# Kernel tuning notes

Measured on AMD Instinct MI355X. Metric: run time of the kernel, lower is better.

Reference implementation:

```python
"""One streaming inference step of a hybrid chunk-causal encoder layer stack (DEPTH layers).

Each layer (macaron, pre-RMSNorm, plain residual adds):
  h = x + 1/2 * SwiGLU_1(RMSNorm(x))
  h = h + W_out @ concat[ConvGroup(z), PoolGroup(z)],   z = RMSNorm(h) @ W_in (one combined projection)
  h = h + 1/2 * SwiGLU_2(RMSNorm(h))
followed by one final RMSNorm after the stack.
  ConvGroup (Conformer convolution module, CONV_CH channels): GLU(value, gate) -> causal depthwise
    conv (width 31) -> RMSNorm over channels -> swish -> (shared output projection W_out).
  PoolGroup (multi-scale PoolFormer mixer, POOL_CH channels in 4 groups): trailing mean over 2/4/8/16
    positions (cumulative-sum form) minus the token, per-group linear map, per-channel scale.
16 learned meta tokens are prepended to every new stream (group i) and dropped from the output.

Inputs:
  x_prompt   (BATCH, SEQ, D_MODEL)          first frames of new streams
  x_sample   (DEC_BATCH, DEC_SEQ, D_MODEL)  next frames of running streams
  state_conv (DEPTH, DEC_BATCH, CONV_K-1, CONV_CH)  last 30 depthwise-conv input rows (GLU outputs)
  state_pool (DEPTH, DEC_BATCH, POOL_HIST, POOL_CH) last 15 pooling input rows
  meta_tokens (N_META, D_MODEL) and per-layer weights (leading DEPTH axis), final_norm (D_MODEL)
Output tuple:
  (y_prompt        (BATCH, SEQ, D_MODEL),
   y_sample        (DEC_BATCH, DEC_SEQ, D_MODEL),
   new_conv_prompt (DEPTH, BATCH, CONV_K-1, CONV_CH),
   new_pool_prompt (DEPTH, BATCH, POOL_HIST, POOL_CH),
   new_conv_sample (DEPTH, DEC_BATCH, CONV_K-1, CONV_CH),
   new_pool_sample (DEPTH, DEC_BATCH, POOL_HIST, POOL_CH))
"""
import jax, jax.numpy as jnp
from jax import lax
import numpy as np

D_MODEL = 2048
BATCH = 1
SEQ = 8192
DEPTH = 1
DEC_BATCH = 32
DEC_SEQ = 16

N_META = 16
CONV_CH = D_MODEL // 2
POOL_CH = D_MODEL - CONV_CH
MIX_WIDTH = CONV_CH + POOL_CH
CONV_K = 31
POOL_WINDOWS = (2, 4, 8, 16)
N_POOL_GROUPS = len(POOL_WINDOWS)
POOL_GROUP = POOL_CH // N_POOL_GROUPS
POOL_HIST = max(POOL_WINDOWS) - 1
D_FF = ((8 * D_MODEL // 3 + 255) // 256) * 256
EPS = 1e-6


def rmsnorm(x, g):
    xf = x.astype(jnp.float32)
    y = xf * lax.rsqrt(jnp.mean(xf * xf, axis=-1, keepdims=True) + EPS)
    return (y * g.astype(jnp.float32)).astype(x.dtype)


def swiglu(x, w_gate, w_up, w_down):
    return (jax.nn.silu(x @ w_gate) * (x @ w_up)) @ w_down


def causal_dwconv(u_ext, w, b):
    c = u_ext.shape[-1]
    y = lax.conv_general_dilated(
        u_ext, w[:, None, :].astype(u_ext.dtype), window_strides=(1,), padding='VALID',
        dimension_numbers=('NWC', 'WIO', 'NWC'), feature_group_count=c)
    return y + b.astype(y.dtype)


def multiscale_pool(u_ext, n_hist):
    total = u_ext.shape[1]
    uf = u_ext.astype(jnp.float32)
    cs = jnp.concatenate([jnp.zeros_like(uf[:, :1]), jnp.cumsum(uf, axis=1)], axis=1)
    idx = np.arange(n_hist, total)
    cs_end = cs[:, n_hist + 1:]
    outs = []
    for g, w in enumerate(POOL_WINDOWS):
        lo = np.maximum(idx + 1 - w, 0)
        count = jnp.asarray((idx + 1 - lo).astype(np.float32))[None, :, None]
        sl = slice(g * POOL_GROUP, (g + 1) * POOL_GROUP)
        window_sum = cs_end[:, :, sl] - jnp.take(cs[:, :, sl], jnp.asarray(lo), axis=1)
        outs.append(window_sum / count - uf[:, n_hist:, sl])
    return jnp.stack(outs, axis=2).astype(u_ext.dtype)


def encoder_layer(x, conv_hist, pool_hist,
                  ffn1_norm, ffn1_w_gate, ffn1_w_up, ffn1_w_down,
                  mix_norm, w_in, conv_w, conv_b, conv_norm, pool_w, pool_scale, w_out,
                  ffn2_norm, ffn2_w_gate, ffn2_w_up, ffn2_w_down):
    b, l, _ = x.shape
    h = x + 0.5 * swiglu(rmsnorm(x, ffn1_norm), ffn1_w_gate, ffn1_w_up, ffn1_w_down)
    z = rmsnorm(h, mix_norm) @ w_in
    a = z[..., :CONV_CH]
    gate = z[..., CONV_CH:2 * CONV_CH]
    u_pool = z[..., 2 * CONV_CH:]
    u_conv = a * jax.nn.sigmoid(gate)
    conv_ext = jnp.concatenate([conv_hist.astype(u_conv.dtype), u_conv], axis=1)
    c = jax.nn.silu(rmsnorm(causal_dwconv(conv_ext, conv_w, conv_b), conv_norm))
    pool_ext = jnp.concatenate([pool_hist.astype(u_pool.dtype), u_pool], axis=1)
    p = multiscale_pool(pool_ext, pool_hist.shape[1])
    p = jnp.einsum('blgc,gcd->blgd', p, pool_w).reshape(b, l, POOL_CH) * pool_scale
    h = h + jnp.concatenate([c, p], axis=-1) @ w_out
    h = h + 0.5 * swiglu(rmsnorm(h, ffn2_norm), ffn2_w_gate, ffn2_w_up, ffn2_w_down)
    return h, conv_ext[:, -(CONV_K - 1):], pool_ext[:, -POOL_HIST:]


def setup_inputs(seed: int = 0) -> dict:
    key = jax.random.key(seed)
    ks = jax.random.split(key, 24)

    def nrm(k, shape, fan_in):
        return jax.random.normal(k, shape, jnp.float32) * (fan_in ** -0.5)

    def gain(k, shape):
        return 1.0 + 0.05 * jax.random.normal(k, shape, jnp.float32)

    return {
        'x_prompt': jax.random.normal(ks[0], (BATCH, SEQ, D_MODEL), jnp.float32),
        'x_sample': jax.random.normal(ks[1], (DEC_BATCH, DEC_SEQ, D_MODEL), jnp.float32),
        'state_conv': 0.5 * jax.random.normal(ks[2], (DEPTH, DEC_BATCH, CONV_K - 1, CONV_CH), jnp.float32),
        'state_pool': jax.random.normal(ks[3], (DEPTH, DEC_BATCH, POOL_HIST, POOL_CH), jnp.float32),
        'meta_tokens': jax.random.normal(ks[4], (N_META, D_MODEL), jnp.float32),
        'ffn1_norm': gain(ks[5], (DEPTH, D_MODEL)),
        'ffn1_w_gate': nrm(ks[6], (DEPTH, D_MODEL, D_FF), D_MODEL),
        'ffn1_w_up': nrm(ks[7], (DEPTH, D_MODEL, D_FF), D_MODEL),
        'ffn1_w_down': nrm(ks[8], (DEPTH, D_FF, D_MODEL), D_FF),
        'mix_norm': gain(ks[9], (DEPTH, D_MODEL)),
        'w_in': nrm(ks[10], (DEPTH, D_MODEL, 2 * CONV_CH + POOL_CH), D_MODEL),
        'conv_w': nrm(ks[11], (DEPTH, CONV_K, CONV_CH), CONV_K),
        'conv_b': 0.02 * jax.random.normal(ks[12], (DEPTH, CONV_CH), jnp.float32),
        'conv_norm': gain(ks[13], (DEPTH, CONV_CH)),
        'pool_w': nrm(ks[14], (DEPTH, N_POOL_GROUPS, POOL_GROUP, POOL_GROUP), POOL_GROUP),
        'pool_scale': gain(ks[15], (DEPTH, POOL_CH)),
        'w_out': nrm(ks[16], (DEPTH, MIX_WIDTH, D_MODEL), MIX_WIDTH),
        'ffn2_norm': gain(ks[17], (DEPTH, D_MODEL)),
        'ffn2_w_gate': nrm(ks[18], (DEPTH, D_MODEL, D_FF), D_MODEL),
        'ffn2_w_up': nrm(ks[19], (DEPTH, D_MODEL, D_FF), D_MODEL),
        'ffn2_w_down': nrm(ks[20], (DEPTH, D_FF, D_MODEL), D_FF),
        'final_norm': gain(ks[21], (D_MODEL,)),
    }


def reference(x_prompt, x_sample, state_conv, state_pool, meta_tokens,
              ffn1_norm, ffn1_w_gate, ffn1_w_up, ffn1_w_down,
              mix_norm, w_in, conv_w, conv_b, conv_norm, pool_w, pool_scale, w_out,
              ffn2_norm, ffn2_w_gate, ffn2_w_up, ffn2_w_down, final_norm):
    b_p = x_prompt.shape[0]
    meta = jnp.broadcast_to(meta_tokens.astype(x_prompt.dtype)[None], (b_p, N_META, D_MODEL))
    h_p = jnp.concatenate([meta, x_prompt], axis=1)
    h_s = x_sample
    conv_p_list, pool_p_list, conv_s_list, pool_s_list = [], [], [], []
    for d in range(DEPTH):
        params = (ffn1_norm[d], ffn1_w_gate[d], ffn1_w_up[d], ffn1_w_down[d],
                  mix_norm[d], w_in[d], conv_w[d], conv_b[d], conv_norm[d], pool_w[d], pool_scale[d], w_out[d],
                  ffn2_norm[d], ffn2_w_gate[d], ffn2_w_up[d], ffn2_w_down[d])
        conv_pad = jnp.zeros((b_p, CONV_K - 1, CONV_CH), h_p.dtype)
        pool_none = jnp.zeros((b_p, 0, POOL_CH), h_p.dtype)
        h_p, cp, pp = encoder_layer(h_p, conv_pad, pool_none, *params)
        h_s, cs_, ps_ = encoder_layer(h_s, state_conv[d], state_pool[d], *params)
        conv_p_list.append(cp)
        pool_p_list.append(pp)
        conv_s_list.append(cs_)
        pool_s_list.append(ps_)
    y_prompt = rmsnorm(h_p, final_norm)[:, N_META:]
    y_sample = rmsnorm(h_s, final_norm)
    new_conv_prompt = jnp.stack(conv_p_list, axis=0)
    new_pool_prompt = jnp.stack(pool_p_list, axis=0)
    new_conv_sample = jnp.stack(conv_s_list, axis=0)
    new_pool_sample = jnp.stack(pool_s_list, axis=0)
    return (y_prompt, y_sample, new_conv_prompt, new_pool_prompt, new_conv_sample, new_pool_sample)
```

## Files before the change

### kernel.hip

```cpp
#include <hip/hip_runtime.h>
#include <hip/hip_cooperative_groups.h>
#include <cstdio>
#include <cstdint>
namespace cg = cooperative_groups;

#ifndef MK_MULTI
#define MK_MULTI 0
#endif

#ifndef PROBE_MASK
#define PROBE_MASK 0
#endif
#ifndef PROBE_SYNCS
#define PROBE_SYNCS 0
#endif
#define LAS __attribute__((address_space(3)))
typedef unsigned short bf16_t;
typedef short bf16x8 __attribute__((ext_vector_type(8)));
typedef float f32x4 __attribute__((ext_vector_type(4)));
typedef float f32x2 __attribute__((ext_vector_type(2)));
typedef unsigned u32x4 __attribute__((ext_vector_type(4)));
typedef unsigned u32x2 __attribute__((ext_vector_type(2)));

constexpr int D = 2048, DFF = 5632, CC = 1024;
constexpr int NPROMPT = 8192, NSAMP = 512, NMETA = 16;
constexpr int MR = NPROMPT + NSAMP;
constexpr int MT = MR + NMETA;
constexpr int MPAD = 8960;
constexpr float EPS = 1e-6f;

constexpr size_t O_Y = 0;
constexpr size_t O_NCP = (size_t)MR * D;
constexpr size_t O_NPP = O_NCP + 30 * CC;
constexpr size_t O_NCS = O_NPP + 15 * CC;
constexpr size_t O_NPS = O_NCS + 32 * 30 * CC;

constexpr size_t SZ_W1 = (size_t)2 * DFF * D * 2, SZ_W2 = (size_t)D * DFF * 2;
constexpr size_t WS_W1A = 0;
constexpr size_t WS_W2A = WS_W1A + SZ_W1;
constexpr size_t WS_WIN = WS_W2A + SZ_W2;
constexpr size_t WS_WOUT = WS_WIN + (size_t)3072 * D * 2;
constexpr size_t WS_WP = WS_WOUT + (size_t)D * D * 2;
constexpr size_t WS_W1B = WS_WP + (size_t)4 * 256 * 256 * 2;
constexpr size_t WS_W2B = WS_W1B + SZ_W1;
constexpr size_t WS_XN = WS_W2B + SZ_W2;
constexpr size_t WS_ACT = WS_XN + (size_t)MPAD * D * 2;
constexpr size_t WS_UC = WS_ACT;
constexpr size_t WS_UP = WS_UC + (size_t)MPAD * CC * 4;
constexpr size_t WS_PP = WS_UP + (size_t)MPAD * CC * 4;
constexpr size_t WS_H1 = WS_ACT + (size_t)MPAD * DFF * 2;
constexpr size_t WS_CTL = WS_H1 + (size_t)MPAD * D * 4;
constexpr size_t CTL_BYTES = 16384;
constexpr size_t WS_END = WS_CTL + CTL_BYTES;
static_assert(WS_PP + (size_t)MR * CC * 2 <= WS_H1, "overlay");

constexpr int LDS_BYTES = 147456;
constexpr int LDSCTL_OFF = 131072;

struct Args {
    const float* in[22];
    float* out;
    unsigned char* ws;
    int ph_lo, ph_hi;
};

__device__ __forceinline__ unsigned cvt_pk_bf16(float lo, float hi) { unsigned r; asm volatile("v_cvt_pk_bf16_f32 %0, %1, %2" : "=v"(r) : "v"(lo), "v"(hi)); return r; }
__device__ __forceinline__ float wave_sum(float v) {
#pragma unroll
    for (int o = 1; o < 64; o <<= 1) v += __shfl_xor(v, o);
    return v;
}
__device__ __forceinline__ float sigmoidf_fast(float x) { return __builtin_amdgcn_rcpf(1.0f + __builtin_amdgcn_exp2f(-1.44269504089f * x)); }

__device__ __forceinline__ const float* xrow(const float* xp, const float* xs, const float* meta, int r) {
    if (r < NPROMPT) return xp + (size_t)r * D;
    if (r < MR) return xs + (size_t)(r - NPROMPT) * D;
    if (r < MT) return meta + (size_t)(r - MR) * D;
    return nullptr;
}

namespace pg8 {
constexpr int BM = 256, BK = 64, HALF = 128, HTB = HALF * BK * 2, STAGE_BYTES = 8 * HTB, NXCD = 8, WGM = 8;
__host__ __device__ __forceinline__ int lds_byte(int r, int c) { const int st = (r >> 4) * 2 + (c >> 5), rr = r & 15, cc = c & 31, ob = rr * 64 + cc * 2; return st * 1024 + (ob ^ (((ob >> 9) & 1) << 5)); }
__host__ __device__ __forceinline__ void stage_rc(int b, int& R, int& C) { const int st = b / 1024, sb = b % 1024, swz = sb ^ (((sb >> 9) & 1) << 5); R = (st >> 1) * 16 + swz / 64; C = (st & 1) * 32 + (swz % 64) / 2; }
__host__ __device__ __forceinline__ int perm32(int rho) { const int n = rho >> 4, i = rho & 15; return 8 * (i >> 2) + 4 * n + (i & 3); }

struct Unit { const char* a; const char* b; int pm, pn, nt; };

struct TileOrder {
    const char* A; const char* Bt; size_t a_pm, a_pn, b_pn; int nM, nN, nwg, G, c, nt;
    __device__ void init(const void* A_, const void* Bt_, size_t a_pm_, size_t a_pn_, size_t b_pn_, int nM_, int nN_, int nt_, int G_, int c_) {
        A = (const char*)A_; Bt = (const char*)Bt_; a_pm = a_pm_; a_pn = a_pn_; b_pn = b_pn_; nM = nM_; nN = nN_; nwg = nM * nN; nt = nt_; G = G_; c = c_; }
    __device__ bool next(int i, Unit& u) const {
        const long L = (long)i * G + c; if (L >= nwg) return false;
        int wgid = (int)L; { const int q = nwg / NXCD, r = nwg % NXCD, xcd = wgid % NXCD, off = wgid / NXCD; wgid = (xcd < r ? xcd * (q + 1) : r * (q + 1) + (xcd - r) * q) + off; }
        const int nig = WGM * nN, gid = wgid / nig, fm = gid * WGM, gsz = (nM - fm) < WGM ? (nM - fm) : WGM;
        u.pm = fm + ((wgid % nig) % gsz); u.pn = (wgid % nig) / gsz; u.nt = nt;
        u.a = A + (size_t)u.pm * a_pm + (size_t)u.pn * a_pn; u.b = Bt + (size_t)u.pn * b_pn; return true;
    }
};

struct SplitOrder {
    const char* A; const char* Bt; size_t a_pm, b_pn; int nt, c;
    __device__ bool next(int i, Unit& u) const {
        if (i > 0) return false;
        const int xcd = c & 7, idx = c >> 3; u.pm = 4 * xcd + (idx & 3); u.pn = idx >> 2; u.nt = nt;
        u.a = A + (size_t)u.pm * a_pm; u.b = Bt + (size_t)u.pn * b_pn; return true;
    }
};
struct TailOrder {
    const char* A; const char* Bt; size_t a_pm, b_pn; int npairs, nu, nch, c;
    __device__ bool next(int i, Unit& u) const {
        if (i > 0) return false;
        const int L = (c & 7) * 32 + (c >> 3); if (L >= nu * nch) return false;
        const int t = L % nu, ch = L / nu, base = npairs / nch, rem = npairs % nch;
        const int start = ch * base + (ch < rem ? ch : rem), np = base + (ch < rem ? 1 : 0);
        u.pm = t; u.pn = ch; u.nt = 2 * np;
        u.a = A + (size_t)(32 + (t >> 3)) * a_pm + (size_t)start * 256; u.b = Bt + (size_t)(t & 7) * b_pn + (size_t)start * 256; return true;
    }
};

template <class Epi, class Sched, bool ALIGN_EPI, bool PERM>
__device__ __forceinline__ void gemm_phase(LAS unsigned char* lds, const int lda, const int ldb, const Sched& S, const Epi& E) {
    const int tid = threadIdx.x, wid = __builtin_amdgcn_readfirstlane(tid >> 6), lane = tid & 63, wr = wid >> 2, wc = wid & 3, fr = lane & 15, fq = lane >> 4;
    unsigned voffA[2], voffB[2];
#pragma unroll
    for (int i = 0; i < 2; ++i) { int R, C; stage_rc(tid * 16 + i * 8192, R, C); const int Rb = PERM ? ((R & ~31) + perm32(R & 31)) : R;
        voffA[i] = (unsigned)(R * lda + C) * 2u; voffB[i] = (unsigned)(Rb * ldb + C) * 2u; }
    const size_t kstep = (size_t)(BK * 2);
    const size_t hstepA = (size_t)HALF * lda * 2, hstepB = (size_t)HALF * ldb * 2;
    const unsigned ldsw = (unsigned)wid * 1024u;
    const int aoff = lds_byte(wr * 64 + fr, fq * 8), boff = lds_byte(wc * 32 + fr, fq * 8);
#define PG8_SA(b, h) (((b) * 2 + (h)) * HTB)
#define PG8_SB(b, h) ((4 + (b) * 2 + (h)) * HTB)
#define PG8_STAGE(bufoff, gbase, voff) do { _Pragma("unroll") for (int _i = 0; _i < 2; ++_i) \
        __builtin_amdgcn_global_load_lds((const unsigned*)((const char*)(gbase) + (voff)[_i]), (LAS unsigned*)(lds + (bufoff) + ldsw + _i * 8192), 16, 0, 0); } while (0)
#define PG8_LDA(dst, b, h) do { _Pragma("unroll") for (int m = 0; m < 4; ++m) _Pragma("unroll") for (int k = 0; k < 2; ++k) dst[m][k] = *(const LAS bf16x8*)(lds + PG8_SA(b, h) + aoff + m * 2048 + k * 1024); } while (0)
#define PG8_LDB(dst, b, h) do { _Pragma("unroll") for (int n = 0; n < 2; ++n) _Pragma("unroll") for (int k = 0; k < 2; ++k) dst[n][k] = *(const LAS bf16x8*)(lds + PG8_SB(b, h) + boff + n * 2048 + k * 1024); } while (0)
#define PG8_MMA(ai, bj, At, Bt) do { __builtin_amdgcn_s_setprio(1); _Pragma("unroll") for (int m = 0; m < 4; ++m) _Pragma("unroll") for (int n = 0; n < 2; ++n) _Pragma("unroll") for (int k = 0; k < 2; ++k) \
        acc[ai][bj][m][n] = __builtin_amdgcn_mfma_f32_16x16x32_bf16(Bt[n][k], At[m][k], acc[ai][bj][m][n], 0, 0, 0); __builtin_amdgcn_s_setprio(0); } while (0)
#define PG8_WAIT_V(n) asm volatile("s_waitcnt vmcnt(" #n ")" ::: "memory")
#define PG8_WAIT_L(n) asm volatile("s_waitcnt lgkmcnt(" #n ")" ::: "memory")
#define PG8_BAR __builtin_amdgcn_s_barrier()
#define PG8_SCHED __builtin_amdgcn_sched_barrier(0)
    Unit cur, nxt; int ui = 0;
    if (!S.next(0, cur)) return;
    f32x4 acc[2][2][4][2];
#pragma unroll
    for (int a = 0; a < 2; ++a)
#pragma unroll
        for (int b = 0; b < 2; ++b)
#pragma unroll
            for (int m = 0; m < 4; ++m)
#pragma unroll
                for (int n = 0; n < 2; ++n) acc[a][b][m][n] = (f32x4){0.f, 0.f, 0.f, 0.f};
    bf16x8 At[4][2], B0[2][2], B1[2][2];
    const char* cA = cur.a; const char* cB = cur.b;
    PG8_STAGE(PG8_SB(0, 0), cB, voffB); PG8_STAGE(PG8_SB(0, 1), cB + hstepB, voffB); PG8_STAGE(PG8_SA(0, 0), cA, voffA); PG8_STAGE(PG8_SA(0, 1), cA + hstepA, voffA);
    if (wr == 1) PG8_BAR;
    PG8_WAIT_V(2); PG8_BAR;
    PG8_STAGE(PG8_SB(1, 0), cB + kstep, voffB); PG8_STAGE(PG8_SA(1, 0), cA + kstep, voffA); PG8_STAGE(PG8_SB(1, 1), cB + hstepB + kstep, voffB);
    PG8_WAIT_V(6); PG8_BAR;
    for (;;) {
        const bool has_next = S.next(ui + 1, nxt);
        const char* nA = has_next ? nxt.a : cA; const char* nB = has_next ? nxt.b : cB;
        const int nt = cur.nt;
        for (int t = 0; t < nt; t += 2) {
            const bool last = (t == nt - 2);
            const char* a1 = cA + (size_t)(t + 1) * kstep;
            const char* a2 = last ? nA : cA + (size_t)(t + 2) * kstep; const char* b2 = last ? nB : cB + (size_t)(t + 2) * kstep;
            const char* a3 = a2 + kstep; const char* b3 = b2 + kstep;
            PG8_LDB(B0, 0, 0); PG8_LDB(B1, 0, 1); PG8_SCHED; PG8_LDA(At, 0, 0); PG8_STAGE(PG8_SA(1, 1), a1 + hstepA, voffA);
            PG8_WAIT_V(8); PG8_WAIT_L(0); PG8_BAR; PG8_MMA(0, 0, At, B0); PG8_MMA(0, 1, At, B1); PG8_BAR; PG8_SCHED;
            PG8_LDA(At, 0, 1); PG8_STAGE(PG8_SB(0, 0), b2, voffB); PG8_STAGE(PG8_SB(0, 1), b2 + hstepB, voffB); PG8_STAGE(PG8_SA(0, 0), a2, voffA);
            PG8_WAIT_V(8); PG8_WAIT_L(0); PG8_BAR; PG8_MMA(1, 0, At, B0); PG8_MMA(1, 1, At, B1); PG8_BAR; PG8_SCHED;
            PG8_LDB(B0, 1, 0); PG8_LDB(B1, 1, 1); PG8_SCHED; PG8_LDA(At, 1, 0); PG8_STAGE(PG8_SA(0, 1), a2 + hstepA, voffA);
            PG8_WAIT_V(8); PG8_WAIT_L(0); PG8_BAR; PG8_MMA(0, 0, At, B0); PG8_MMA(0, 1, At, B1); PG8_BAR; PG8_SCHED;
            PG8_LDA(At, 1, 1); PG8_STAGE(PG8_SB(1, 0), b3, voffB); PG8_STAGE(PG8_SB(1, 1), b3 + hstepB, voffB); PG8_STAGE(PG8_SA(1, 0), a3, voffA);
            PG8_WAIT_V(8); PG8_WAIT_L(0); PG8_BAR; PG8_MMA(1, 0, At, B0); PG8_MMA(1, 1, At, B1); PG8_BAR; PG8_SCHED;
        }
        if constexpr (ALIGN_EPI) { if (wr == 0) PG8_BAR; }
        E(acc, cur, wr, wc, fr, fq);
        if (!has_next) break;
#pragma unroll
        for (int a = 0; a < 2; ++a)
#pragma unroll
            for (int b = 0; b < 2; ++b)
#pragma unroll
                for (int m = 0; m < 4; ++m)
#pragma unroll
                    for (int n = 0; n < 2; ++n) acc[a][b][m][n] = (f32x4){0.f, 0.f, 0.f, 0.f};
        cur = nxt; cA = nA; cB = nB; ++ui;
        if constexpr (ALIGN_EPI) { if (wr == 1) PG8_BAR; }
    }
    PG8_WAIT_V(0);
    if constexpr (!ALIGN_EPI) { if (wr == 0) PG8_BAR; }
    PG8_BAR;
#undef PG8_SA
#undef PG8_SB
#undef PG8_STAGE
#undef PG8_LDA
#undef PG8_LDB
#undef PG8_MMA
#undef PG8_WAIT_V
#undef PG8_WAIT_L
#undef PG8_BAR
#undef PG8_SCHED
}
}

struct EpiSwiglu {
    bf16_t* O;
    __device__ __forceinline__ void operator()(const f32x4 (&acc)[2][2][4][2], const pg8::Unit& u, int wr, int wc, int fr, int fq) const {
        const int row0 = u.pm * 256 + wr * 64 + fr, col0 = u.pn * 128 + wc * 32 + 8 * fq;
#pragma unroll
        for (int ai = 0; ai < 2; ++ai)
#pragma unroll
            for (int m = 0; m < 4; ++m) {
                bf16_t* rowp = O + (size_t)(row0 + ai * 128 + m * 16) * DFF + col0;
                float o[8];
#pragma unroll
                for (int n = 0; n < 2; ++n)
#pragma unroll
                    for (int j = 0; j < 4; ++j) { const float g = acc[ai][0][m][n][j], up = acc[ai][1][m][n][j]; o[4 * n + j] = g * sigmoidf_fast(g) * up; }
                u32x4 w; w.x = cvt_pk_bf16(o[0], o[1]); w.y = cvt_pk_bf16(o[2], o[3]); w.z = cvt_pk_bf16(o[4], o[5]); w.w = cvt_pk_bf16(o[6], o[7]);
                *(u32x4*)rowp = w;
            }
    }
};
template <bool XMODE> struct EpiResid {
    const float* base; const float* xs; const float* meta; float* out; float scale;
    __device__ __forceinline__ void operator()(const f32x4 (&acc)[2][2][4][2], const pg8::Unit& u, int wr, int wc, int fr, int fq) const {
        const int row0 = u.pm * 256 + wr * 64 + fr, col0 = u.pn * 256 + wc * 32 + 4 * fq;
#pragma unroll
        for (int ai = 0; ai < 2; ++ai)
#pragma unroll
            for (int m = 0; m < 4; ++m) {
                const int r = row0 + ai * 128 + m * 16;
                const float* bp = XMODE ? xrow(base, xs, meta, r) : base + (size_t)r * D;
                float* op = out + (size_t)r * D + col0;
#pragma unroll
                for (int bj = 0; bj < 2; ++bj)
#pragma unroll
                    for (int n = 0; n < 2; ++n) {
                        f32x4 bv = (f32x4){0.f, 0.f, 0.f, 0.f};
                        if (!XMODE || bp) bv = *(const f32x4*)(bp + col0 + bj * 128 + n * 16);
                        *(f32x4*)(op + bj * 128 + n * 16) = bv + acc[ai][bj][m][n] * scale;
                    }
            }
    }
};
struct EpiGluPool {
    float* UC; float* UP;
    __device__ __forceinline__ void operator()(const f32x4 (&acc)[2][2][4][2], const pg8::Unit& u, int wr, int wc, int fr, int fq) const {
        const int row0 = u.pm * 256 + wr * 64 + fr;
        if (u.pn < 8) {
            const int col0 = u.pn * 128 + wc * 32 + 4 * fq;
#pragma unroll
            for (int ai = 0; ai < 2; ++ai)
#pragma unroll
                for (int m = 0; m < 4; ++m) {
                    float* op = UC + (size_t)(row0 + ai * 128 + m * 16) * CC + col0;
#pragma unroll
                    for (int n = 0; n < 2; ++n) {
                        const f32x4 a = acc[ai][0][m][n], g = acc[ai][1][m][n]; f32x4 o;
#pragma unroll
                        for (int j = 0; j < 4; ++j) o[j] = a[j] * sigmoidf_fast(g[j]);
                        *(f32x4*)(op + n * 16) = o;
                    }
                }
        } else {
            const int col0 = (u.pn - 8) * 256 + wc * 32 + 4 * fq;
#pragma unroll
            for (int ai = 0; ai < 2; ++ai)
#pragma unroll
                for (int m = 0; m < 4; ++m) {
                    float* op = UP + (size_t)(row0 + ai * 128 + m * 16) * CC + col0;
#pragma unroll
                    for (int bj = 0; bj < 2; ++bj)
#pragma unroll
                        for (int n = 0; n < 2; ++n) *(f32x4*)(op + bj * 128 + n * 16) = acc[ai][bj][m][n];
                }
        }
    }
};
struct EpiPool {
    bf16_t* MIX; const float* scale;
    __device__ __forceinline__ void operator()(const f32x4 (&acc)[2][2][4][2], const pg8::Unit& u, int wr, int wc, int fr, int fq) const {
        const int row0 = u.pm * 256 + wr * 64 + fr, c0 = u.pn * 256 + wc * 32 + 8 * fq;
        f32x4 sv[2][2];
#pragma unroll
        for (int bj = 0; bj < 2; ++bj)
#pragma unroll
            for (int n = 0; n < 2; ++n) sv[bj][n] = *(const f32x4*)(scale + c0 + bj * 128 + 4 * n);
#pragma unroll
        for (int ai = 0; ai < 2; ++ai)
#pragma unroll
            for (int m = 0; m < 4; ++m) {
                bf16_t* rowp = MIX + (size_t)(row0 + ai * 128 + m * 16) * 2048 + 1024 + c0;
#pragma unroll
                for (int bj = 0; bj < 2; ++bj) {
                    const f32x4 v0 = acc[ai][bj][m][0] * sv[bj][0], v1 = acc[ai][bj][m][1] * sv[bj][1];
                    u32x4 w; w.x = cvt_pk_bf16(v0[0], v0[1]); w.y = cvt_pk_bf16(v0[2], v0[3]); w.z = cvt_pk_bf16(v1[0], v1[1]); w.w = cvt_pk_bf16(v1[2], v1[3]);
                    *(u32x4*)(rowp + bj * 128) = w;
                }
            }
    }
};

struct EpiPartial {
    float* part; int nch;
    __device__ __forceinline__ void operator()(const f32x4 (&acc)[2][2][4][2], const pg8::Unit& u, int wr, int wc, int fr, int fq) const {
        float* tp = part + ((size_t)(u.pm * nch + u.pn) << 16) + (size_t)(wr * 64 + fr) * 256 + wc * 32 + 4 * fq;
#pragma unroll
        for (int ai = 0; ai < 2; ++ai)
#pragma unroll
            for (int m = 0; m < 4; ++m)
#pragma unroll
                for (int bj = 0; bj < 2; ++bj)
#pragma unroll
                    for (int n = 0; n < 2; ++n) *(f32x4*)(tp + (ai * 128 + m * 16) * 256 + bj * 128 + n * 16) = acc[ai][bj][m][n];
    }
};
template <bool FINAL> __device__ __forceinline__ void heavy_row(const float* base_row, float scale, const float* part, int nch, int trow, int lr, const float* g, float* hout, bf16_t* xn, int lane) {
    f32x4 v[8];
#pragma unroll
    for (int j = 0; j < 8; ++j) v[j] = (f32x4){0.f, 0.f, 0.f, 0.f};
    const float* pp = part + (size_t)lr * 256 + 4 * lane;
    for (int c = 0; c < nch; ++c) {
#pragma unroll
        for (int j = 0; j < 8; ++j) v[j] += *(const f32x4*)(pp + ((size_t)((trow * 8 + j) * nch + c) << 16));
    }
    float s = 0.f;
#pragma unroll
    for (int j = 0; j < 8; ++j) {
        f32x4 b = (f32x4){0.f, 0.f, 0.f, 0.f};
        if (base_row) b = *((const f32x4*)base_row + lane + 64 * j);
        v[j] = b + v[j] * scale;
        s += (v[j].x * v[j].x + v[j].y * v[j].y) + (v[j].z * v[j].z + v[j].w * v[j].w);
    }
    const float rs = rsqrtf(wave_sum(s) * (1.f / D) + EPS);
    const f32x4* gr = (const f32x4*)g + lane;
#pragma unroll
    for (int j = 0; j < 8; ++j) {
        const f32x4 gv = gr[64 * j]; const f32x4 y = v[j] * rs * gv;
        if (FINAL) { *((f32x4*)hout + lane + 64 * j) = y; }
        else { *((f32x4*)hout + lane + 64 * j) = v[j]; *((u32x2*)xn + lane + 64 * j) = (u32x2){cvt_pk_bf16(y.x, y.y), cvt_pk_bf16(y.z, y.w)}; }
    }
}

template <int N, int K> __device__ __forceinline__ void cvt_item(const float* __restrict__ src, bf16_t* __restrict__ dst, int item, int mode, int lane) {
    constexpr int NB = N / 64;
    const int kb = item / NB, nb = item % NB, n0 = nb * 64, k0 = kb * 64;
    int row0;
    if (mode == 0) row0 = n0;
    else if (mode == 1) row0 = 256 * (n0 >> 7) + (n0 & 127);
    else if (mode == 2) row0 = 256 * (n0 >> 7) + 128 + (n0 & 127);
    else row0 = n0 < 1024 ? 256 * (n0 >> 7) + (n0 & 127) : (n0 < 2048 ? 256 * ((n0 - 1024) >> 7) + 128 + ((n0 - 1024) & 127) : n0);
    const float* s = src + (size_t)k0 * N + n0 + lane;
    bf16_t* d = dst + (size_t)(row0 + lane) * K + k0;
#pragma unroll
    for (int h = 0; h < 2; ++h) {
        float v[32];
#pragma unroll
        for (int i = 0; i < 32; ++i) v[i] = s[(size_t)(h * 32 + i) * N];
#pragma unroll
        for (int q = 0; q < 4; ++q) {
            u32x4 w; w.x = cvt_pk_bf16(v[8 * q], v[8 * q + 1]); w.y = cvt_pk_bf16(v[8 * q + 2], v[8 * q + 3]); w.z = cvt_pk_bf16(v[8 * q + 4], v[8 * q + 5]); w.w = cvt_pk_bf16(v[8 * q + 6], v[8 * q + 7]);
            *(u32x4*)(d + h * 32 + q * 8) = w;
        }
    }
}

__device__ __forceinline__ void norm_row_bf16(const float* src, const float* g, bf16_t* dst, int lane) {
    u32x2* o8 = (u32x2*)dst + lane;
    if (!src) {
#pragma unroll
        for (int j = 0; j < 8; ++j) o8[64 * j] = (u32x2){0u, 0u};
        return;
    }
    const f32x4* xr = (const f32x4*)src + lane; const f32x4* gr = (const f32x4*)g + lane;
    f32x4 v[8]; float s = 0.f;
#pragma unroll
    for (int j = 0; j < 8; ++j) { v[j] = xr[64 * j]; s += (v[j].x * v[j].x + v[j].y * v[j].y) + (v[j].z * v[j].z + v[j].w * v[j].w); }
    const float rs = rsqrtf(wave_sum(s) * (1.f / D) + EPS);
#pragma unroll
    for (int j = 0; j < 8; ++j) { const f32x4 gv = gr[64 * j]; const f32x4 y = v[j] * rs * gv; o8[64 * j] = (u32x2){cvt_pk_bf16(y.x, y.y), cvt_pk_bf16(y.z, y.w)}; }
}
__device__ __forceinline__ void norm_row_f32_inplace(float* row, const float* g, int lane) {
    f32x4* xr = (f32x4*)row + lane; const f32x4* gr = (const f32x4*)g + lane;
    f32x4 v[8]; float s = 0.f;
#pragma unroll
    for (int j = 0; j < 8; ++j) { v[j] = xr[64 * j]; s += (v[j].x * v[j].x + v[j].y * v[j].y) + (v[j].z * v[j].z + v[j].w * v[j].w); }
    const float rs = rsqrtf(wave_sum(s) * (1.f / D) + EPS);
#pragma unroll
    for (int j = 0; j < 8; ++j) { const f32x4 gv = gr[64 * j]; xr[64 * j] = v[j] * rs * gv; }
}

__device__ __forceinline__ const float* conv_src_row(int it, int e, const float* UC, const float* sc, bool& ok) {
    const int p = 16 * it - 14 + e, b = it - 512;
    const size_t rp = (size_t)(p < 16 ? (p < 0 ? 0 : MR + p) : p - 16);
    const float* a0 = UC + rp * CC;
    const float* a1 = e < 30 ? sc + (size_t)(b * 30 + e) * CC : UC + (size_t)(NPROMPT + 16 * b + e - 30) * CC;
    ok = (it >= 512) || (p >= 0);
    return it < 512 ? a0 : a1;
}
__device__ __forceinline__ const float* pool_src_row(int it, int e, const float* UP, const float* sp) {
    const int p = 16 * it + 1 + e, b = it - 512;
    const float* a0 = UP + (size_t)(p < 16 ? MR + p : p - 16) * CC;
    const float* a1 = e < 15 ? sp + (size_t)(b * 15 + e) * CC : UP + (size_t)(NPROMPT + 16 * b + e - 15) * CC;
    return it < 512 ? a0 : a1;
}
__device__ __forceinline__ void mixer_item(int it, const float* UC, const float* UP, const float* sc, const float* sp, const float* conv_w, const float* conv_b, const float* conv_norm,
                                           bf16_t* MIX, bf16_t* PP, float* out, const LAS float* wl, LAS float* red, int tid) {
    const int lane = tid & 63, wave = tid >> 6, ch = 2 * tid;
    const bool wstate = (it >= 511);
    float* ncv = out + (it == 511 ? O_NCP : O_NCS + (size_t)(it - 512) * 30 * CC);
    float* npl = out + (it == 511 ? O_NPP : O_NPS + (size_t)(it - 512) * 15 * CC);
    f32x2 ext[46];
#pragma unroll
    for (int e = 0; e < 46; ++e) {
        bool ok; const float* rp = conv_src_row(it, e, UC, sc, ok);
        const f32x2 v = *(const f32x2*)(rp + ch);
        ext[e] = ok ? v : (f32x2){0.f, 0.f};
    }
    const f32x2 bias = *(const f32x2*)(conv_b + ch);
    if (wstate) {
#pragma unroll
        for (int i = 0; i < 30; ++i) *(f32x2*)(ncv + (size_t)i * CC + ch) = ext[16 + i];
    }
    f32x2 y[16];
#pragma unroll
    for (int t = 0; t < 16; ++t) y[t] = bias;
#pragma unroll
    for (int j = 0; j < 31; ++j) {
        const f32x2 wj = *(const LAS f32x2*)(wl + j * CC + ch);
#pragma unroll
        for (int t = 0; t < 16; ++t) y[t] += wj * ext[t + j];
    }
    float ss[16];
#pragma unroll
    for (int t = 0; t < 16; ++t) ss[t] = wave_sum(y[t].x * y[t].x + y[t].y * y[t].y);
    __syncthreads();
    if (lane == 0) {
#pragma unroll
        for (int t = 0; t < 16; ++t) red[wave * 16 + t] = ss[t];
    }
    __syncthreads();
    const f32x2 gcn = *(const f32x2*)(conv_norm + ch);
#pragma unroll
    for (int t = 0; t < 16; ++t) {
        float s = 0.f;
#pragma unroll
        for (int q = 0; q < 8; ++q) s += red[q * 16 + t];
        const float rs = rsqrtf(s * (1.f / CC) + EPS);
        const float a = y[t].x * rs * gcn.x, b = y[t].y * rs * gcn.y;
        const float ca = a * sigmoidf_fast(a), cb = b * sigmoidf_fast(b);
        *(unsigned*)(MIX + (size_t)(16 * it + t) * 2048 + ch) = cvt_pk_bf16(ca, cb);
    }
    const int wwin = 2 << (tid >> 7);
    const float inv = 1.0f / (float)wwin;
    f32x2 x[31];
#pragma unroll
    for (int e = 0; e < 31; ++e) { const float* rp = pool_src_row(it, e, UP, sp); x[e] = *(const f32x2*)(rp + ch); }
    if (wstate) {
#pragma unroll
        for (int i = 0; i < 15; ++i) *(f32x2*)(npl + (size_t)i * CC + ch) = x[16 + i];
    }
#pragma unroll
    for (int t = 0; t < 16; ++t) {
        f32x2 s = (f32x2){0.f, 0.f};
#pragma unroll
        for (int k = 0; k < 16; ++k) { const f32x2 xv = x[15 + t - k]; s += (k < wwin) ? xv : (f32x2){0.f, 0.f}; }
        const f32x2 p = s * inv - x[15 + t];
        *(unsigned*)(PP + (size_t)(16 * it + t) * CC + ch) = cvt_pk_bf16(p.x, p.y);
    }
}

__device__ __forceinline__ void thin_swiglu_unit(const bf16_t* A, const bf16_t* Bt, int pn, bf16_t* ACT, int wave, int lane) {
    const int fr = lane & 15, fq = lane >> 4;
    const bf16x8* ap = (const bf16x8*)(A + (size_t)fr * D + 8 * fq);
    const bf16x8* gp = (const bf16x8*)(Bt + (size_t)(256 * pn + 16 * wave + fr) * D + 8 * fq);
    const bf16x8* up = (const bf16x8*)(Bt + (size_t)(256 * pn + 128 + 16 * wave + fr) * D + 8 * fq);
    f32x4 ag = (f32x4){0.f, 0.f, 0.f, 0.f}, au = (f32x4){0.f, 0.f, 0.f, 0.f};
    for (int k0 = 0; k0 < D / 32; k0 += 8) {
        bf16x8 a[8], g[8], u[8];
#pragma unroll
        for (int i = 0; i < 8; ++i) { a[i] = ap[(k0 + i) * 4]; g[i] = gp[(k0 + i) * 4]; u[i] = up[(k0 + i) * 4]; }
#pragma unroll
        for (int i = 0; i < 8; ++i) {
            ag = __builtin_amdgcn_mfma_f32_16x16x32_bf16(g[i], a[i], ag, 0, 0, 0);
            au = __builtin_amdgcn_mfma_f32_16x16x32_bf16(u[i], a[i], au, 0, 0, 0);
        }
    }
    float o[4];
#pragma unroll
    for (int j = 0; j < 4; ++j) o[j] = ag[j] * sigmoidf_fast(ag[j]) * au[j];
    *(u32x2*)(ACT + (size_t)(MR + fr) * DFF + 128 * pn + 16 * wave + 4 * fq) = (u32x2){cvt_pk_bf16(o[0], o[1]), cvt_pk_bf16(o[2], o[3])};
}

#define XB_TMO      128
#define XB_XCNT(j)  (256  + 64 * (j))
#define XB_XSUB(j)  (1280 + 64 * (j))
#define XB_XGEN(j)  (2304 + 64 * (j))
#define XB_TOP      3328
#define XB_TOPGEN   3392
#define XCD_BAR_WORDS 3456
#define XB_SPIN_CAP (1u << 18)

__device__ __forceinline__ unsigned xb_ld(unsigned* p)              { return __hip_atomic_load(p, __ATOMIC_RELAXED, __HIP_MEMORY_SCOPE_AGENT); }
__device__ __forceinline__ unsigned xb_add(unsigned* p, unsigned v) { return __hip_atomic_fetch_add(p, v, __ATOMIC_RELAXED, __HIP_MEMORY_SCOPE_AGENT); }
__device__ __forceinline__ unsigned xb_xcc_id() { return (unsigned)__builtin_amdgcn_s_getreg((3 << 11) | 20) & 0xFu; }
#define XB_SPIN(cond, bar) do { unsigned _sp = 0; while (cond) { __builtin_amdgcn_s_sleep(1); \
    if ((++_sp & 255u) == 0u) { if (xb_ld(&(bar)[XB_TMO])) break; if (_sp > XB_SPIN_CAP) { atomicAdd(&(bar)[XB_TMO], 1u); break; } } } } while (0)

struct XcdBarrier {
    unsigned* bar; unsigned x;
    volatile LAS unsigned* st;
};

__device__ __forceinline__ XcdBarrier xcd_barrier_post(unsigned* bar, volatile LAS unsigned* st) {
    XcdBarrier b; b.bar = bar; b.x = xb_xcc_id(); b.st = st;
    if (threadIdx.x == 0) (void)xb_add(&bar[XB_XCNT(b.x)], 1u);
    return b;
}
__device__ __forceinline__ void xcd_barrier_complete(unsigned* bar, unsigned x, unsigned& nloc, unsigned& nx) {
    const unsigned G = gridDim.x * gridDim.y * gridDim.z;
    unsigned sum, cnt, mine, sp = 0u;
    for (;;) {
        sum = 0u; cnt = 0u; mine = 0u;
#pragma unroll
        for (unsigned j = 0; j < 16; ++j) { const unsigned c = xb_ld(&bar[XB_XCNT(j)]); sum += c; cnt += (c > 0u) ? 1u : 0u; mine = (j == x) ? c : mine; }
        if (sum == G) break;
        __builtin_amdgcn_s_sleep(1);
        if ((++sp & 255u) == 0u) { if (xb_ld(&bar[XB_TMO])) break; if (sp > XB_SPIN_CAP) { atomicAdd(&bar[XB_TMO], 1u); break; } }
    }
    nloc = mine > 0u ? mine : 1u; nx = cnt > 0u ? cnt : 1u;
}

__device__ __forceinline__ void xcd_barrier(const XcdBarrier& b) {
    asm volatile("s_waitcnt vmcnt(0)" ::: "memory");
    __syncthreads();
    if (threadIdx.x == 0) {
        unsigned* bar = b.bar;
        __builtin_amdgcn_s_waitcnt(0);
        unsigned nloc = b.st[0], nx = b.st[1];
        if (nloc == 0u) { xcd_barrier_complete(bar, b.x, nloc, nx); b.st[0] = nloc; b.st[1] = nx; }
        const unsigned old = xb_add(&bar[XB_XSUB(b.x)], 1u);
        const unsigned gen = old / nloc;
        if (old + 1u == (gen + 1u) * nloc) {
            __builtin_amdgcn_fence(__ATOMIC_RELEASE, "agent");
            asm volatile("s_waitcnt vmcnt(0)" ::: "memory");
            const unsigned og = xb_add(&bar[XB_TOP], 1u);
            const unsigned tg = og / nx;
            if (og + 1u == (tg + 1u) * nx) xb_add(&bar[XB_TOPGEN], 1u);
            else XB_SPIN(xb_ld(&bar[XB_TOPGEN]) == tg, bar);
            __builtin_amdgcn_fence(__ATOMIC_ACQUIRE, "agent");
            xb_add(&bar[XB_XGEN(b.x)], 1u);
            asm volatile("s_waitcnt vmcnt(0)" ::: "memory");
        } else {
            XB_SPIN(xb_ld(&bar[XB_XGEN(b.x)]) == gen, bar);
            __builtin_amdgcn_fence(__ATOMIC_ACQUIRE, "agent");
            asm volatile("s_waitcnt vmcnt(0)" ::: "memory");
        }
    }
    __syncthreads();
}

constexpr int N_PHASES = 12;
__global__ void __launch_bounds__(512, 2) mk_fwd(Args args) {
    extern __shared__ __attribute__((aligned(16))) unsigned char lds_raw[];
    LAS unsigned char* lds = (LAS unsigned char*)lds_raw;
    cg::grid_group grid = cg::this_grid();
    const int tid = threadIdx.x, lane = tid & 63, wave = __builtin_amdgcn_readfirstlane(tid >> 6);
    const int G = gridDim.x, bx = blockIdx.x;
    const int gw = bx * 8 + wave, NGW = G * 8;
    unsigned char* ws = args.ws;
    const float* x_prompt = args.in[0]; const float* x_sample = args.in[1]; const float* state_conv = args.in[2]; const float* state_pool = args.in[3]; const float* meta = args.in[4];
    const float* ffn1_norm = args.in[5]; const float* mix_norm = args.in[9]; const float* conv_w = args.in[11]; const float* conv_b = args.in[12]; const float* conv_norm = args.in[13];
    const float* pool_scale = args.in[15]; const float* ffn2_norm = args.in[17]; const float* final_norm = args.in[21];
    bf16_t* W1A = (bf16_t*)(ws + WS_W1A); bf16_t* W2A = (bf16_t*)(ws + WS_W2A); bf16_t* WIN = (bf16_t*)(ws + WS_WIN); bf16_t* WOUT = (bf16_t*)(ws + WS_WOUT); bf16_t* WP = (bf16_t*)(ws + WS_WP);
    bf16_t* W1B = (bf16_t*)(ws + WS_W1B); bf16_t* W2B = (bf16_t*)(ws + WS_W2B);
    bf16_t* XN = (bf16_t*)(ws + WS_XN); bf16_t* MIX = XN; bf16_t* ACT = (bf16_t*)(ws + WS_ACT);
    float* UC = (float*)(ws + WS_UC); float* UP = (float*)(ws + WS_UP); bf16_t* PP = (bf16_t*)(ws + WS_PP);
    float* H1 = (float*)(ws + WS_H1); float* H2 = args.out + O_Y;
    float* PART_A = args.out;
    float* PART_B = (float*)(ws + WS_ACT);
    float* PART_C = H1;
    const int lo = args.ph_lo, hi = args.ph_hi;
    for (int u = tid; u < (LDS_BYTES - LDSCTL_OFF) / 4; u += 512) ((LAS unsigned*)(lds + LDSCTL_OFF))[u] = 0u;
    __syncthreads();
    XcdBarrier bar = xcd_barrier_post((unsigned*)(ws + WS_CTL), (volatile LAS unsigned*)(lds + LDSCTL_OFF + 64));
    if (lo == -12345) grid.sync();
#define IN(k) (lo <= (k) && (k) < hi)
#define REP(k) for (int rep_ = 0; rep_ < 1 + ((PROBE_MASK >> (k)) & 1); ++rep_)
#define SEAM(k) do { if (IN(k) && IN((k) + 1)) xcd_barrier(bar); } while (0)

    for (int i_ = 0; i_ < PROBE_SYNCS; ++i_) xcd_barrier(bar);
    if (IN(0)) REP(0) {
        constexpr int I_F = 32 * 88, I_IN = 32 * 48, I_OUT = 32 * 32, I_P = 16;
        constexpr int NITEMS = 6 * I_F + I_IN + I_OUT + 4 * I_P;
        for (int it = gw; it < NITEMS; it += NGW) {
            int r = it;
            if (r < I_F) { cvt_item<DFF, D>(args.in[6], W1A, r, 1, lane); continue; } r -= I_F;
            if (r < I_F) { cvt_item<DFF, D>(args.in[7], W1A, r, 2, lane); continue; } r -= I_F;
            if (r < I_F) { cvt_item<D, DFF>(args.in[8], W2A, r, 0, lane); continue; } r -= I_F;
            if (r < I_IN) { cvt_item<3072, D>(args.in[10], WIN, r, 3, lane); continue; } r -= I_IN;
            if (r < I_OUT) { cvt_item<D, D>(args.in[16], WOUT, r, 0, lane); continue; } r -= I_OUT;
            if (r < I_F) { cvt_item<DFF, D>(args.in[18], W1B, r, 1, lane); continue; } r -= I_F;
            if (r < I_F) { cvt_item<DFF, D>(args.in[19], W1B, r, 2, lane); continue; } r -= I_F;
            if (r < I_F) { cvt_item<D, DFF>(args.in[20], W2B, r, 0, lane); continue; } r -= I_F;
            const int g = r / I_P; cvt_item<256, 256>(args.in[14] + (size_t)g * 65536, WP + (size_t)g * 65536, r % I_P, 0, lane);
        }
        for (int m = gw; m < MPAD; m += NGW) norm_row_bf16(xrow(x_prompt, x_sample, meta, m), ffn1_norm, XN + (size_t)m * D, lane);
    }
    SEAM(0);
    if (IN(1)) REP(1) {
        pg8::TileOrder S; S.init(XN, W1A, (size_t)256 * D * 2, 0, (size_t)256 * D * 2, MR / 256, 2 * DFF / 256, D / 64, G, bx);
        EpiSwiglu E{ACT};
        pg8::gemm_phase<EpiSwiglu, pg8::TileOrder, true, true>(lds, D, D, S, E);
        const int nfull = (MR / 256) * (2 * DFF / 256) % G, nidle = G - nfull;
        if (bx >= nfull) for (int j = bx - nfull; j < 2 * DFF / 256; j += nidle) thin_swiglu_unit(XN + (size_t)MR * D, W1A, j, ACT, wave, lane);
    }
    SEAM(1);
    if (IN(2)) REP(2) {
        {   pg8::SplitOrder S{(const char*)ACT, (const char*)W2A, (size_t)256 * DFF * 2, (size_t)256 * DFF * 2, DFF / 64, bx};
            EpiResid<true> E{x_prompt, x_sample, meta, H1, 0.5f};
            pg8::gemm_phase<EpiResid<true>, pg8::SplitOrder, false, false>(lds, DFF, DFF, S, E); }
        {   pg8::TailOrder S{(const char*)ACT, (const char*)W2A, (size_t)256 * DFF * 2, (size_t)256 * DFF * 2, DFF / 128, 24, 10, bx};
            EpiPartial E{PART_A, 10};
            pg8::gemm_phase<EpiPartial, pg8::TailOrder, false, false>(lds, DFF, DFF, S, E); }
    }
    SEAM(2);
    if (IN(3)) REP(3) {
        for (int m = gw; m < NPROMPT; m += NGW) norm_row_bf16(H1 + (size_t)m * D, mix_norm, XN + (size_t)m * D, lane);
        for (int h = wave * G + bx; h < MPAD - NPROMPT; h += 8 * G) {
            const int m = NPROMPT + h;
            if (m < MT) heavy_row<false>(xrow(x_prompt, x_sample, meta, m), 0.5f, PART_A, 10, h >> 8, h & 255, mix_norm, H1 + (size_t)m * D, XN + (size_t)m * D, lane);
            else norm_row_bf16(nullptr, mix_norm, XN + (size_t)m * D, lane);
        }
    }
    SEAM(3);
    if (IN(4)) REP(4) {
        pg8::TileOrder S; S.init(XN, WIN, (size_t)256 * D * 2, 0, (size_t)256 * D * 2, MPAD / 256, 3072 / 256, D / 64, G, bx);
        EpiGluPool E{UC, UP};
        pg8::gemm_phase<EpiGluPool, pg8::TileOrder, true, false>(lds, D, D, S, E);
    }
    SEAM(4);
    if (IN(5)) REP(5) {
        LAS float* wl = (LAS float*)lds;
        for (int i = tid; i < 31 * CC / 4; i += 512) *((LAS f32x4*)wl + i) = *((const f32x4*)conv_w + i);
        __syncthreads();
        for (int it = bx; it < 544; it += G)
            mixer_item(it, UC, UP, state_conv, state_pool, conv_w, conv_b, conv_norm, MIX, PP, args.out, wl, wl + 31 * CC, tid);
        __syncthreads();
    }
    SEAM(5);
    if (IN(6)) REP(6) {
        pg8::TileOrder S; S.init(PP, WP, (size_t)256 * CC * 2, (size_t)256 * 2, (size_t)256 * 256 * 2, MR / 256, 4, 256 / 64, G, bx);
        EpiPool E{MIX, pool_scale};
        pg8::gemm_phase<EpiPool, pg8::TileOrder, true, true>(lds, CC, 256, S, E);
    }
    SEAM(6);
    if (IN(7)) REP(7) {
        {   pg8::SplitOrder S{(const char*)MIX, (const char*)WOUT, (size_t)256 * D * 2, (size_t)256 * D * 2, D / 64, bx};
            EpiResid<false> E{H1, nullptr, nullptr, H2, 1.0f};
            pg8::gemm_phase<EpiResid<false>, pg8::SplitOrder, false, false>(lds, D, D, S, E); }
        {   pg8::TailOrder S{(const char*)MIX, (const char*)WOUT, (size_t)256 * D * 2, (size_t)256 * D * 2, D / 128, 16, 16, bx};
            EpiPartial E{PART_B, 16};
            pg8::gemm_phase<EpiPartial, pg8::TailOrder, false, false>(lds, D, D, S, E); }
    }
    SEAM(7);
    if (IN(8)) REP(8) {
        for (int m = gw; m < NPROMPT; m += NGW) norm_row_bf16(H2 + (size_t)m * D, ffn2_norm, XN + (size_t)m * D, lane);
        for (int h = wave * G + bx; h < NSAMP; h += 8 * G) {
            const int m = NPROMPT + h;
            heavy_row<false>(H1 + (size_t)m * D, 1.0f, PART_B, 16, h >> 8, h & 255, ffn2_norm, H2 + (size_t)m * D, XN + (size_t)m * D, lane);
        }
    }
    SEAM(8);
    if (IN(9)) REP(9) {
        pg8::TileOrder S; S.init(XN, W1B, (size_t)256 * D * 2, 0, (size_t)256 * D * 2, MR / 256, 2 * DFF / 256, D / 64, G, bx);
        EpiSwiglu E{ACT};
        pg8::gemm_phase<EpiSwiglu, pg8::TileOrder, true, true>(lds, D, D, S, E);
    }
    SEAM(9);
    if (IN(10)) REP(10) {
        {   pg8::SplitOrder S{(const char*)ACT, (const char*)W2B, (size_t)256 * DFF * 2, (size_t)256 * DFF * 2, DFF / 64, bx};
            EpiResid<false> E{H2, nullptr, nullptr, H2, 0.5f};
            pg8::gemm_phase<EpiResid<false>, pg8::SplitOrder, false, false>(lds, DFF, DFF, S, E); }
        {   pg8::TailOrder S{(const char*)ACT, (const char*)W2B, (size_t)256 * DFF * 2, (size_t)256 * DFF * 2, DFF / 128, 16, 16, bx};
            EpiPartial E{PART_C, 16};
            pg8::gemm_phase<EpiPartial, pg8::TailOrder, false, false>(lds, DFF, DFF, S, E); }
    }
    SEAM(10);
    if (IN(11)) REP(11) {
        for (int m = gw; m < NPROMPT; m += NGW) norm_row_f32_inplace(H2 + (size_t)m * D, final_norm, lane);
        for (int h = wave * G + bx; h < NSAMP; h += 8 * G) {
            const int m = NPROMPT + h;
            heavy_row<true>(H2 + (size_t)m * D, 0.5f, PART_C, 16, h >> 8, h & 255, final_norm, H2 + (size_t)m * D, nullptr, lane);
        }
    }
#undef IN
#undef SEAM
}

extern "C" void kernel_launch(void* const* d_in, const int* in_sizes, int n_in, void* d_out, int out_size, void* d_ws, size_t ws_size, hipStream_t stream) {
    static int grid = 0;
    if (grid == 0) {
        if (n_in != 22 || ws_size < WS_END) { fprintf(stderr, "kernel_launch: unexpected n_in %d / ws_size %zu (need %zu)\n", n_in, ws_size, (size_t)WS_END); grid = -1; return; }
        int dev = 0, cus = 0, per_cu = 0;
        (void)hipGetDevice(&dev); (void)hipDeviceGetAttribute(&cus, hipDeviceAttributeMultiprocessorCount, dev);
        if (hipFuncSetAttribute((const void*)mk_fwd, hipFuncAttributeMaxDynamicSharedMemorySize, LDS_BYTES) != hipSuccess) { fprintf(stderr, "kernel_launch: hipFuncSetAttribute failed\n"); grid = -1; return; }
        if (hipOccupancyMaxActiveBlocksPerMultiprocessor(&per_cu, (const void*)mk_fwd, 512, LDS_BYTES) != hipSuccess || per_cu < 1) { fprintf(stderr, "kernel_launch: occupancy query says %d\n", per_cu); per_cu = 1; }
        (void)hipGetLastError();
        grid = cus * 1;
        if (grid <= 0) grid = 256;
    }
    if (grid < 0) return;
    if (hipMemsetAsync((char*)d_ws + WS_CTL, 0, CTL_BYTES, stream) != hipSuccess) { fprintf(stderr, "kernel_launch: memset of the barrier words failed\n"); return; }
    Args a{};
    for (int i = 0; i < 22; ++i) a.in[i] = (const float*)d_in[i];
    a.out = (float*)d_out; a.ws = (unsigned char*)d_ws;
#if MK_MULTI
    for (int p = 0; p < N_PHASES; ++p) { a.ph_lo = p; a.ph_hi = p + 1; hipLaunchKernelGGL(mk_fwd, dim3(grid), dim3(512), LDS_BYTES, stream, a); }
#else
    a.ph_lo = 0; a.ph_hi = N_PHASES;
    void* kargs[] = {&a};
    hipError_t e = hipLaunchCooperativeKernel((const void*)mk_fwd, dim3(grid), dim3(512), kargs, LDS_BYTES, stream);
    if (e != hipSuccess) fprintf(stderr, "kernel_launch: cooperative launch failed: %s (grid %d)\n", hipGetErrorString(e), grid);
#endif
}
```

Baseline: 1.645 ms.

## Overlap weight conversion with first GEMM and transpose conversions through LDS

Phase 0 now converts only the FFN1 gate/up weights. The remaining weight fp32→bf16 conversions move into phase 1, where they run on the blocks beyond the first 224, in parallel with the FFN1 GEMM on those 224 blocks. The conversion routine is rewritten to double-buffer 64-row loads and to transpose through padded LDS scratch, so global stores become coalesced 16-byte writes. The thin swiglu tail path is dropped and the GEMM now covers the padded M. The risks are fewer blocks for GEMM1 and higher register pressure from the two 64-float buffers.

```diff
diff --git a/kernel.hip b/kernel.hip
--- a/kernel.hip
+++ b/kernel.hip
@@ -55,7 +55,7 @@
 static_assert(WS_PP + (size_t)MR * CC * 2 <= WS_H1, "overlay");
 
 constexpr int LDS_BYTES = 147456;
-constexpr int LDSCTL_OFF = 131072;
+constexpr int LDSCTL_OFF = 135168;
 
 struct Args {
     const float* in[22];
@@ -349,26 +349,51 @@
     }
 }
 
-template <int N, int K> __device__ __forceinline__ void cvt_item(const float* __restrict__ src, bf16_t* __restrict__ dst, int item, int mode, int lane) {
+struct CvtItem { const float* s; bf16_t* d; size_t ldn, ldk; };
+__device__ __forceinline__ int cvt_row0(int mode, int n0) {
+    if (mode == 0) return n0;
+    if (mode == 1) return 256 * (n0 >> 7) + (n0 & 127);
+    if (mode == 2) return 256 * (n0 >> 7) + 128 + (n0 & 127);
+    return n0 < 1024 ? 256 * (n0 >> 7) + (n0 & 127) : (n0 < 2048 ? 256 * ((n0 - 1024) >> 7) + 128 + ((n0 - 1024) & 127) : n0);
+}
+template <int N, int K> __device__ __forceinline__ CvtItem cvt_make(const float* src, bf16_t* dst, int item, int mode, int lane) {
     constexpr int NB = N / 64;
-    const int kb = item / NB, nb = item % NB, n0 = nb * 64, k0 = kb * 64;
-    int row0;
-    if (mode == 0) row0 = n0;
-    else if (mode == 1) row0 = 256 * (n0 >> 7) + (n0 & 127);
-    else if (mode == 2) row0 = 256 * (n0 >> 7) + 128 + (n0 & 127);
-    else row0 = n0 < 1024 ? 256 * (n0 >> 7) + (n0 & 127) : (n0 < 2048 ? 256 * ((n0 - 1024) >> 7) + 128 + ((n0 - 1024) & 127) : n0);
-    const float* s = src + (size_t)k0 * N + n0 + lane;
-    bf16_t* d = dst + (size_t)(row0 + lane) * K + k0;
-#pragma unroll
-    for (int h = 0; h < 2; ++h) {
-        float v[32];
-#pragma unroll
-        for (int i = 0; i < 32; ++i) v[i] = s[(size_t)(h * 32 + i) * N];
-#pragma unroll
-        for (int q = 0; q < 4; ++q) {
-            u32x4 w; w.x = cvt_pk_bf16(v[8 * q], v[8 * q + 1]); w.y = cvt_pk_bf16(v[8 * q + 2], v[8 * q + 3]); w.z = cvt_pk_bf16(v[8 * q + 4], v[8 * q + 5]); w.w = cvt_pk_bf16(v[8 * q + 6], v[8 * q + 7]);
-            *(u32x4*)(d + h * 32 + q * 8) = w;
-        }
+    const int kb = item / NB, nb = item - kb * NB, n0 = nb * 64, k0 = kb * 64;
+    CvtItem c; c.s = src + (size_t)k0 * N + n0 + lane; c.d = dst + (size_t)cvt_row0(mode, n0) * K + k0; c.ldn = N; c.ldk = K; return c;
+}
+__device__ __forceinline__ void cvt_load64(float (&v)[64], const float* s, size_t ldn) {
+#pragma unroll
+    for (int i = 0; i < 64; ++i) v[i] = s[(size_t)i * ldn];
+}
+__device__ __forceinline__ void cvt_xpose_store(const float (&v)[64], bf16_t* d, size_t ldk, LAS float* scr, int lane) {
+#pragma unroll
+    for (int i = 0; i < 64; ++i) scr[i * 65 + lane] = v[i];
+    asm volatile("s_waitcnt lgkmcnt(0)" ::: "memory");
+    const int c = lane & 7, nl = lane >> 3;
+#pragma unroll
+    for (int j = 0; j < 8; ++j) {
+        const LAS float* q = scr + (8 * c) * 65 + nl + 8 * j;
+        u32x4 w; w.x = cvt_pk_bf16(q[0], q[65]); w.y = cvt_pk_bf16(q[2 * 65], q[3 * 65]); w.z = cvt_pk_bf16(q[4 * 65], q[5 * 65]); w.w = cvt_pk_bf16(q[6 * 65], q[7 * 65]);
+        *(u32x4*)(d + (size_t)(nl + 8 * j) * ldk + 8 * c) = w;
+    }
+    asm volatile("s_waitcnt lgkmcnt(0)" ::: "memory");
+}
+template <class Get> __device__ __forceinline__ void cvt_stream(int first, int stride, int n, LAS float* scr, int lane, const Get& get) {
+    if (first >= n) return;
+    float va[64], vb[64];
+    int it = first; CvtItem cur = get(it);
+    cvt_load64(va, cur.s, cur.ldn);
+    for (;;) {
+        int nx = it + stride; bool has = nx < n; CvtItem nd = cur;
+        if (has) { nd = get(nx); cvt_load64(vb, nd.s, nd.ldn); }
+        cvt_xpose_store(va, cur.d, cur.ldk, scr, lane);
+        if (!has) break;
+        cur = nd; it = nx;
+        nx = it + stride; has = nx < n;
+        if (has) { nd = get(nx); cvt_load64(va, nd.s, nd.ldn); }
+        cvt_xpose_store(vb, cur.d, cur.ldk, scr, lane);
+        if (!has) break;
+        cur = nd; it = nx;
     }
 }
 
@@ -475,28 +500,6 @@
         const f32x2 p = s * inv - x[15 + t];
         *(unsigned*)(PP + (size_t)(16 * it + t) * CC + ch) = cvt_pk_bf16(p.x, p.y);
     }
-}
-
-__device__ __forceinline__ void thin_swiglu_unit(const bf16_t* A, const bf16_t* Bt, int pn, bf16_t* ACT, int wave, int lane) {
-    const int fr = lane & 15, fq = lane >> 4;
-    const bf16x8* ap = (const bf16x8*)(A + (size_t)fr * D + 8 * fq);
-    const bf16x8* gp = (const bf16x8*)(Bt + (size_t)(256 * pn + 16 * wave + fr) * D + 8 * fq);
-    const bf16x8* up = (const bf16x8*)(Bt + (size_t)(256 * pn + 128 + 16 * wave + fr) * D + 8 * fq);
-    f32x4 ag = (f32x4){0.f, 0.f, 0.f, 0.f}, au = (f32x4){0.f, 0.f, 0.f, 0.f};
-    for (int k0 = 0; k0 < D / 32; k0 += 8) {
-        bf16x8 a[8], g[8], u[8];
-#pragma unroll
-        for (int i = 0; i < 8; ++i) { a[i] = ap[(k0 + i) * 4]; g[i] = gp[(k0 + i) * 4]; u[i] = up[(k0 + i) * 4]; }
-#pragma unroll
-        for (int i = 0; i < 8; ++i) {
-            ag = __builtin_amdgcn_mfma_f32_16x16x32_bf16(g[i], a[i], ag, 0, 0, 0);
-            au = __builtin_amdgcn_mfma_f32_16x16x32_bf16(u[i], a[i], au, 0, 0, 0);
-        }
-    }
-    float o[4];
-#pragma unroll
-    for (int j = 0; j < 4; ++j) o[j] = ag[j] * sigmoidf_fast(ag[j]) * au[j];
-    *(u32x2*)(ACT + (size_t)(MR + fr) * DFF + 128 * pn + 16 * wave + 4 * fq) = (u32x2){cvt_pk_bf16(o[0], o[1]), cvt_pk_bf16(o[2], o[3])};
 }
 
 #define XB_TMO      128
@@ -597,30 +600,39 @@
 #define SEAM(k) do { if (IN(k) && IN((k) + 1)) xcd_barrier(bar); } while (0)
 
     for (int i_ = 0; i_ < PROBE_SYNCS; ++i_) xcd_barrier(bar);
+    constexpr int I_F = 32 * 88, I_IN = 32 * 48, I_OUT = 32 * 32, I_P = 16;
+    constexpr int G_GEMM1 = 224;
     if (IN(0)) REP(0) {
-        constexpr int I_F = 32 * 88, I_IN = 32 * 48, I_OUT = 32 * 32, I_P = 16;
-        constexpr int NITEMS = 6 * I_F + I_IN + I_OUT + 4 * I_P;
-        for (int it = gw; it < NITEMS; it += NGW) {
-            int r = it;
-            if (r < I_F) { cvt_item<DFF, D>(args.in[6], W1A, r, 1, lane); continue; } r -= I_F;
-            if (r < I_F) { cvt_item<DFF, D>(args.in[7], W1A, r, 2, lane); continue; } r -= I_F;
-            if (r < I_F) { cvt_item<D, DFF>(args.in[8], W2A, r, 0, lane); continue; } r -= I_F;
-            if (r < I_IN) { cvt_item<3072, D>(args.in[10], WIN, r, 3, lane); continue; } r -= I_IN;
-            if (r < I_OUT) { cvt_item<D, D>(args.in[16], WOUT, r, 0, lane); continue; } r -= I_OUT;
-            if (r < I_F) { cvt_item<DFF, D>(args.in[18], W1B, r, 1, lane); continue; } r -= I_F;
-            if (r < I_F) { cvt_item<DFF, D>(args.in[19], W1B, r, 2, lane); continue; } r -= I_F;
-            if (r < I_F) { cvt_item<D, DFF>(args.in[20], W2B, r, 0, lane); continue; } r -= I_F;
-            const int g = r / I_P; cvt_item<256, 256>(args.in[14] + (size_t)g * 65536, WP + (size_t)g * 65536, r % I_P, 0, lane);
-        }
+        cvt_stream(gw, NGW, 2 * I_F, (LAS float*)lds + wave * (64 * 65), lane, [&](int it) {
+            return it < I_F ? cvt_make<DFF, D>(args.in[6], W1A, it, 1, lane) : cvt_make<DFF, D>(args.in[7], W1A, it - I_F, 2, lane); });
         for (int m = gw; m < MPAD; m += NGW) norm_row_bf16(xrow(x_prompt, x_sample, meta, m), ffn1_norm, XN + (size_t)m * D, lane);
     }
     SEAM(0);
     if (IN(1)) REP(1) {
-        pg8::TileOrder S; S.init(XN, W1A, (size_t)256 * D * 2, 0, (size_t)256 * D * 2, MR / 256, 2 * DFF / 256, D / 64, G, bx);
-        EpiSwiglu E{ACT};
-        pg8::gemm_phase<EpiSwiglu, pg8::TileOrder, true, true>(lds, D, D, S, E);
-        const int nfull = (MR / 256) * (2 * DFF / 256) % G, nidle = G - nfull;
-        if (bx >= nfull) for (int j = bx - nfull; j < 2 * DFF / 256; j += nidle) thin_swiglu_unit(XN + (size_t)MR * D, W1A, j, ACT, wave, lane);
+        if (bx < G_GEMM1 || G <= G_GEMM1) {
+            pg8::TileOrder S; S.init(XN, W1A, (size_t)256 * D * 2, 0, (size_t)256 * D * 2, MPAD / 256, 2 * DFF / 256, D / 64, G > G_GEMM1 ? G_GEMM1 : G, bx);
+            EpiSwiglu E{ACT};
+            pg8::gemm_phase<EpiSwiglu, pg8::TileOrder, true, true>(lds, D, D, S, E);
+        }
+        if (bx >= G_GEMM1 || G <= G_GEMM1) {
+            constexpr int NITEMS = 4 * I_F + I_IN + I_OUT + 4 * I_P;
+            const int cw = (G > G_GEMM1 ? (bx - G_GEMM1) : bx) * 8 + wave, ncw = (G > G_GEMM1 ? (G - G_GEMM1) : G) * 8;
+            cvt_stream(cw, ncw, NITEMS, (LAS float*)lds + wave * (64 * 65), lane, [&](int it) {
+                int r = it;
+                if (r < I_F) return cvt_make<D, DFF>(args.in[8], W2A, r, 0, lane);
+                r -= I_F;
+                if (r < I_IN) return cvt_make<3072, D>(args.in[10], WIN, r, 3, lane);
+                r -= I_IN;
+                if (r < I_OUT) return cvt_make<D, D>(args.in[16], WOUT, r, 0, lane);
+                r -= I_OUT;
+                if (r < 4 * I_P) { const int g = r / I_P; return cvt_make<256, 256>(args.in[14] + (size_t)g * 65536, WP + (size_t)g * 65536, r % I_P, 0, lane); }
+                r -= 4 * I_P;
+                if (r < I_F) return cvt_make<DFF, D>(args.in[18], W1B, r, 1, lane);
+                r -= I_F;
+                if (r < I_F) return cvt_make<DFF, D>(args.in[19], W1B, r, 2, lane);
+                r -= I_F;
+                return cvt_make<D, DFF>(args.in[20], W2B, r, 0, lane); });
+        }
     }
     SEAM(1);
     if (IN(2)) REP(2) {
```

Result: faster. 1.470 ms (-10.6%).
